# Kernel tuning notes

Measured on AMD Instinct MI355X. Metric: run time of the kernel, lower is better.

Reference implementation:

```python
"""Two-layer bidirectional hybrid encoder trunk.

Layer 0 (even): pre-RMSNorm -> one combined q/k/v projection whose columns are
partitioned between mixer A (LongNet-style dilated sliding-window attention,
8 heads, ALiBi) and mixer B (NATTEN-style 2-D neighbourhood attention, 8 heads,
learned 2-D relative position bias); head outputs concatenated -> one output
projection -> residual add; then pre-RMSNorm SwiGLU FFN -> residual add.
Layer 1 (odd): pre-RMSNorm -> differential attention (8 heads, ALiBi on both
maps, learned lambda, per-head RMSNorm) -> output projection -> residual add;
then pre-RMSNorm SwiGLU FFN -> residual add. Final RMSNorm.

Input  x: (BATCH, SEQ, D_MODEL) float32.  Output: (BATCH, SEQ, D_MODEL).
"""
import math
import jax, jax.numpy as jnp
from jax import lax
import numpy as np

D_MODEL = 1024
BATCH = 16
SEQ = 4096
DEPTH = 2

HEAD_DIM = 64
N_HEADS_A = 8
N_HEADS_B = 8
W_A = N_HEADS_A * HEAD_DIM
W_B = N_HEADS_B * HEAD_DIM
DILATED_PAIRS = ((128, 1), (512, 4), (2048, 16))
DSW_BLOCK = 64
GRID_W = 64
NA_ROWS = 8
NA_COLS = 16
NA_COL_BLOCK = 16
NA_COL_REGION = NA_COL_BLOCK + NA_COLS
N_HEADS_C = D_MODEL // (2 * HEAD_DIM)
DIFF_BLOCK = 128
D_FF = -(-8 * D_MODEL // (3 * 256)) * 256
RMS_EPS = 1e-6
SUBLN_EPS = 1e-5


def rmsnorm(x, g, eps=RMS_EPS):
    xf = x.astype(jnp.float32)
    y = xf * lax.rsqrt(jnp.mean(xf * xf, axis=-1, keepdims=True) + eps)
    return (y * g.astype(jnp.float32)).astype(x.dtype)


def alibi_slopes(n):
    return jnp.exp2(-8.0 * jnp.arange(1, n + 1, dtype=jnp.float32) / n)


def lambda_init_fn(layer):
    return 0.8 - 0.6 * math.exp(-0.3 * layer)


def swiglu(h, w_gate, w_up, w_down):
    return (jax.nn.silu(h @ w_gate) * (h @ w_up)) @ w_down


def dilated_window_branch(q, k, v, slopes, window, dilation):
    """q,k,v: (B,H,T,Dh) float32. Each query t attends to t + j*dilation for
    |j| <= window/(2*dilation). Returns normalised output (B,H,T,Dh) and the
    log softmax denominator (B,H,T)."""
    B, H, T, Dh = q.shape
    half = window // (2 * dilation)
    L = T // dilation
    nb = -(-L // DSW_BLOCK)
    Lq = nb * DSW_BLOCK
    K = DSW_BLOCK + 2 * half

    def strided(a):
        return a.reshape(B, H, L, dilation, Dh).transpose(0, 1, 3, 2, 4)

    qs = jnp.pad(strided(q), ((0, 0), (0, 0), (0, 0), (0, Lq - L), (0, 0)))
    kpad = ((0, 0), (0, 0), (0, 0), (half, Lq - L + half), (0, 0))
    ks = jnp.pad(strided(k), kpad)
    vs = jnp.pad(strided(v), kpad)
    key_idx = np.arange(nb)[:, None] * DSW_BLOCK + np.arange(K)[None, :]
    kb = ks[:, :, :, key_idx, :]
    vb = vs[:, :, :, key_idx, :]
    qb = qs.reshape(B, H, dilation, nb, DSW_BLOCK, Dh)
    off = np.arange(K)[None, :] - half - np.arange(DSW_BLOCK)[:, None]
    key_j = key_idx - half
    valid = ((np.abs(off)[None] <= half)
             & (key_j[:, None, :] >= 0) & (key_j[:, None, :] < L))
    s = jnp.einsum('bhrnqd,bhrnkd->bhrnqk', qb, kb) * (HEAD_DIM ** -0.5)
    dist = (np.abs(off) * dilation).astype(np.float32)
    s = s - (slopes[:, None, None] * dist[None])[None, :, None, None]
    s = jnp.where(valid[None, None, None], s, -jnp.inf)
    m = jnp.max(s, axis=-1, keepdims=True)
    p = jnp.exp(s - m)
    l = jnp.sum(p, axis=-1, keepdims=True)
    o = jnp.einsum('bhrnqk,bhrnkd->bhrnqd', p, vb) / l
    lse = (m + jnp.log(l))[..., 0]
    o = o.reshape(B, H, dilation, Lq, Dh)[:, :, :, :L].transpose(0, 1, 3, 2, 4).reshape(B, H, T, Dh)
    lse = lse.reshape(B, H, dilation, Lq)[..., :L].transpose(0, 1, 3, 2).reshape(B, H, T)
    return o, lse


def dilated_mixture_attention(q, k, v):
    """LongNet mixture: branches combined weighted by their softmax denominators."""
    H = q.shape[1]
    slopes = alibi_slopes(H)
    outs, lses = [], []
    for window, dilation in DILATED_PAIRS:
        o, lse = dilated_window_branch(q, k, v, slopes, window, dilation)
        outs.append(o)
        lses.append(lse)
    wts = jax.nn.softmax(jnp.stack(lses, axis=0), axis=0)
    y = wts[0][..., None] * outs[0]
    for i in range(1, len(outs)):
        y = y + wts[i][..., None] * outs[i]
    return y


def neighborhood_attention(q, k, v, rpb):
    """q,k,v: (B,H,T,Dh) float32 on a (ROWS, GRID_W) grid; rpb: (H, 2*NA_ROWS-1, 2*NA_COLS-1).
    Each token attends to its clamped kh x NA_COLS neighbourhood."""
    B, H, T, Dh = q.shape
    rows = T // GRID_W
    kh = min(NA_ROWS, rows)
    n_cb = GRID_W // NA_COL_BLOCK
    qg = q.reshape(B, H, rows, GRID_W, Dh)
    kg = k.reshape(B, H, rows, GRID_W, Dh)
    vg = v.reshape(B, H, rows, GRID_W, Dh)
    cb_start = np.clip(np.arange(n_cb) * NA_COL_BLOCK - NA_COLS // 2, 0, GRID_W - NA_COL_REGION)
    key_cols = cb_start[:, None] + np.arange(NA_COL_REGION)[None, :]
    q_cols = np.arange(GRID_W).reshape(n_cb, NA_COL_BLOCK)
    wc = np.clip(q_cols - NA_COLS // 2, 0, GRID_W - NA_COLS)[..., None]
    kc = key_cols[:, None, :]
    col_valid = (kc >= wc) & (kc < wc + NA_COLS)
    col_bias_idx = np.clip(kc - q_cols[..., None] + NA_COLS - 1, 0, 2 * NA_COLS - 2)
    scale = HEAD_DIM ** -0.5

    def row_step(r):
        rs = jnp.clip(r - kh // 2, 0, rows - kh)
        k_rows = lax.dynamic_slice_in_dim(kg, rs, kh, axis=2)
        v_rows = lax.dynamic_slice_in_dim(vg, rs, kh, axis=2)
        q_row = lax.dynamic_index_in_dim(qg, r, axis=2, keepdims=False)
        k_blk = k_rows[:, :, :, key_cols, :]
        v_blk = v_rows[:, :, :, key_cols, :]
        q_blk = q_row.reshape(B, H, n_cb, NA_COL_BLOCK, Dh)
        s = jnp.einsum('bhcqd,bhrckd->bhcqrk', q_blk, k_blk) * scale
        row_idx = (rs + jnp.arange(kh) - r + NA_ROWS - 1)[None, None, :, None]
        bias = rpb[:, row_idx, col_bias_idx[:, :, None, :]]
        s = s + bias[None].astype(jnp.float32)
        s = jnp.where(col_valid[:, :, None, :], s, -jnp.inf)
        p = jax.nn.softmax(s.reshape(B, H, n_cb, NA_COL_BLOCK, kh * NA_COL_REGION), axis=-1)
        p = p.reshape(s.shape)
        o = jnp.einsum('bhcqrk,bhrckd->bhcqd', p, v_blk)
        return o.reshape(B, H, GRID_W, Dh)

    out = lax.map(row_step, jnp.arange(rows))
    return out.transpose(1, 2, 0, 3, 4).reshape(B, H, T, Dh)


def differential_attention(q, k, v, lam):
    """q,k: (B,H,2,T,Dh); v: (B,H,T,2Dh) float32. Dense bidirectional, ALiBi on both maps."""
    B, H, _, T, Dh = q.shape
    slopes = alibi_slopes(H)
    nq = T // DIFF_BLOCK
    q_blocks = q.reshape(B, H, 2, nq, DIFF_BLOCK, Dh).transpose(3, 0, 1, 2, 4, 5)
    kpos = jnp.arange(T)
    scale = Dh ** -0.5

    def block(args):
        qb, start = args
        s = jnp.einsum('bhiqd,bhikd->bhiqk', qb, k) * scale
        qpos = start + jnp.arange(DIFF_BLOCK)
        dist = jnp.abs(qpos[:, None] - kpos[None, :]).astype(jnp.float32)
        s = s - (slopes[:, None, None] * dist[None])[None, :, None]
        p = jax.nn.softmax(s, axis=-1)
        a = p[:, :, 0] - lam * p[:, :, 1]
        return jnp.einsum('bhqk,bhkd->bhqd', a, v)

    out = lax.map(block, (q_blocks, jnp.arange(nq) * DIFF_BLOCK))
    return out.transpose(1, 2, 0, 3, 4).reshape(B, H, T, 2 * Dh)


def even_mixer(h, w_in, w_out, rpb):
    B, T, _ = h.shape
    proj = (h @ w_in).astype(jnp.float32)
    cuts = np.cumsum([W_A, W_A, W_A, W_B, W_B])
    qa, ka, va, qb, kb, vb = jnp.split(proj, cuts, axis=-1)

    def heads(a):
        return a.reshape(B, T, -1, HEAD_DIM).transpose(0, 2, 1, 3)

    ya = dilated_mixture_attention(heads(qa), heads(ka), heads(va))
    yb = neighborhood_attention(heads(qb), heads(kb), heads(vb), rpb)
    y = jnp.concatenate([ya, yb], axis=1).transpose(0, 2, 1, 3).reshape(B, T, W_A + W_B)
    return y.astype(h.dtype) @ w_out


def odd_mixer(h, w_qkv, w_out, lam_q1, lam_k1, lam_q2, lam_k2, subln, layer):
    B, T, _ = h.shape
    proj = (h @ w_qkv).astype(jnp.float32)
    q, k, v = jnp.split(proj, 3, axis=-1)
    q = q.reshape(B, T, N_HEADS_C, 2, HEAD_DIM).transpose(0, 2, 3, 1, 4)
    k = k.reshape(B, T, N_HEADS_C, 2, HEAD_DIM).transpose(0, 2, 3, 1, 4)
    v = v.reshape(B, T, N_HEADS_C, 2 * HEAD_DIM).transpose(0, 2, 1, 3)
    lam_init = lambda_init_fn(layer)
    f32 = jnp.float32
    lam = (jnp.exp(jnp.sum(lam_q1.astype(f32) * lam_k1.astype(f32)))
           - jnp.exp(jnp.sum(lam_q2.astype(f32) * lam_k2.astype(f32))) + lam_init)
    y = differential_attention(q, k, v, lam)
    y = rmsnorm(y, subln, SUBLN_EPS) * (1.0 - lam_init)
    y = y.transpose(0, 2, 1, 3).reshape(B, T, N_HEADS_C * 2 * HEAD_DIM)
    return y.astype(h.dtype) @ w_out


def setup_inputs(seed: int = 0) -> dict:
    key = jax.random.key(seed)
    ks = jax.random.split(key, 24)
    f32 = jnp.float32

    def w(k, shape, fan_in):
        return jax.random.normal(k, shape, f32) * fan_in ** -0.5

    def gain(k, n):
        return 1.0 + 0.02 * jax.random.normal(k, (n,), f32)

    D = D_MODEL
    WC = N_HEADS_C * 2 * HEAD_DIM
    return {
        "x": jax.random.normal(ks[0], (BATCH, SEQ, D), f32),
        "a0_norm": gain(ks[1], D),
        "a0_w_in": w(ks[2], (D, 3 * W_A + 3 * W_B), D),
        "a0_w_out": w(ks[3], (W_A + W_B, D), W_A + W_B),
        "a0_rpb": 0.1 * jax.random.normal(ks[4], (N_HEADS_B, 2 * NA_ROWS - 1, 2 * NA_COLS - 1), f32),
        "f0_norm": gain(ks[5], D),
        "f0_w_gate": w(ks[6], (D, D_FF), D),
        "f0_w_up": w(ks[7], (D, D_FF), D),
        "f0_w_down": w(ks[8], (D_FF, D), D_FF),
        "a1_norm": gain(ks[9], D),
        "a1_w_qkv": w(ks[10], (D, 3 * WC), D),
        "a1_w_out": w(ks[11], (WC, D), WC),
        "a1_lam_q1": 0.1 * jax.random.normal(ks[12], (HEAD_DIM,), f32),
        "a1_lam_k1": 0.1 * jax.random.normal(ks[13], (HEAD_DIM,), f32),
        "a1_lam_q2": 0.1 * jax.random.normal(ks[14], (HEAD_DIM,), f32),
        "a1_lam_k2": 0.1 * jax.random.normal(ks[15], (HEAD_DIM,), f32),
        "a1_subln": gain(ks[16], 2 * HEAD_DIM),
        "f1_norm": gain(ks[17], D),
        "f1_w_gate": w(ks[18], (D, D_FF), D),
        "f1_w_up": w(ks[19], (D, D_FF), D),
        "f1_w_down": w(ks[20], (D_FF, D), D_FF),
        "final_norm": gain(ks[21], D),
    }


def reference(x, a0_norm, a0_w_in, a0_w_out, a0_rpb, f0_norm, f0_w_gate, f0_w_up, f0_w_down,
              a1_norm, a1_w_qkv, a1_w_out, a1_lam_q1, a1_lam_k1, a1_lam_q2, a1_lam_k2, a1_subln,
              f1_norm, f1_w_gate, f1_w_up, f1_w_down, final_norm):
    ffn_params = [(f0_norm, f0_w_gate, f0_w_up, f0_w_down),
                  (f1_norm, f1_w_gate, f1_w_up, f1_w_down)]
    for layer in range(DEPTH):
        if layer % 2 == 0:
            x = x + even_mixer(rmsnorm(x, a0_norm), a0_w_in, a0_w_out, a0_rpb)
        else:
            x = x + odd_mixer(rmsnorm(x, a1_norm), a1_w_qkv, a1_w_out,
                              a1_lam_q1, a1_lam_k1, a1_lam_q2, a1_lam_k2, a1_subln, layer)
        g, wg, wu, wd = ffn_params[layer]
        x = x + swiglu(rmsnorm(x, g), wg, wu, wd)
    return rmsnorm(x, final_norm)
```

## Files before the change

### kernel.hip

```cpp
#include <hip/hip_runtime.h>
#include <hip/hip_cooperative_groups.h>
#include <cstdio>
#include <cstdint>
namespace cg = cooperative_groups;
#ifndef MK_DUP_MASK
#define MK_DUP_MASK 0x0
#endif
#ifndef MK_ONE_LAUNCH
#define MK_ONE_LAUNCH 1
#endif
namespace pg8 {
#define PG8_LAS __attribute__((address_space(3)))
typedef unsigned short bf16_t;
typedef short bf16x8 __attribute__((ext_vector_type(8)));
typedef float f32x4 __attribute__((ext_vector_type(4)));
typedef unsigned u32x4 __attribute__((ext_vector_type(4)));
constexpr int BM = 256, BK = 64, HALF = 128, HTB = HALF * BK * 2  , STAGE_BYTES = 8 * HTB, NXCD = 8, WGM = 8;

__host__ __device__ __forceinline__ int lds_byte(int r, int c) { const int st = (r >> 4) * 2 + (c >> 5), rr = r & 15, cc = c & 31, ob = rr * 64 + cc * 2; return st * 1024 + (ob ^ (((ob >> 9) & 1) << 5)); }
__host__ __device__ __forceinline__ void stage_rc(int b, int& R, int& C) { const int st = b / 1024, sb = b % 1024, swz = sb ^ (((sb >> 9) & 1) << 5); R = (st >> 1) * 16 + swz / 64; C = (st & 1) * 32 + (swz % 64) / 2; }
__host__ __device__ __forceinline__ int perm32(int rho) { const int n = rho >> 4, i = rho & 15; return 8 * (i >> 2) + 4 * n + (i & 3); }

struct Unit { int pm, pn; };
struct Gemm { const bf16_t* A; const bf16_t* Bt; int M, N, K; };
// ... 86 lines not shown
            PG8_WAIT_V(8); PG8_WAIT_L(0); PG8_BAR; PG8_MMA(1, 0, At, B0); PG8_MMA(1, 1, At, B1); PG8_BAR; PG8_SCHED;
            } else {
            PG8_LDB(B0, 0, 0); PG8_SCHED; PG8_LDA(At, 0, 0); PG8_STAGE(PG8_SA(1, 1), a1 + hstep, voffA);
            PG8_WAIT_L(8); PG8_BAR; PG8_WAIT_L(0); PG8_MMA(0, 0, At, B0); PG8_BAR; PG8_SCHED;
            PG8_LDB(B1, 0, 1); PG8_STAGE(PG8_SB(0, 0), b2, voffB);
            PG8_BAR; PG8_WAIT_L(0); PG8_MMA(0, 1, At, B1); PG8_BAR;
            PG8_LDA(At, 0, 1); PG8_STAGE(PG8_SA(0, 0), a2, voffA);
            PG8_BAR; PG8_WAIT_L(0); PG8_MMA(1, 0, At, B0); PG8_BAR; PG8_SCHED;
            PG8_STAGE(PG8_SB(0, 1), b2 + hstep, voffB);
            PG8_WAIT_V(6); PG8_BAR; PG8_MMA(1, 1, At, B1); PG8_BAR;
            PG8_LDB(B0, 1, 0); PG8_SCHED; PG8_LDA(At, 1, 0); PG8_STAGE(PG8_SA(0, 1), a2 + hstep, voffA);
            PG8_WAIT_L(8); PG8_BAR; PG8_WAIT_L(0); PG8_MMA(0, 0, At, B0); PG8_BAR; PG8_SCHED;
            PG8_LDB(B1, 1, 1); PG8_STAGE(PG8_SB(1, 0), b3, voffB);
            PG8_BAR; PG8_WAIT_L(0); PG8_MMA(0, 1, At, B1); PG8_BAR;
            PG8_LDA(At, 1, 1); PG8_STAGE(PG8_SA(1, 0), a3, voffA);
            PG8_BAR; PG8_WAIT_L(0); PG8_MMA(1, 0, At, B0); PG8_BAR; PG8_SCHED;
            PG8_STAGE(PG8_SB(1, 1), b3 + hstep, voffB);
            PG8_WAIT_V(6); PG8_BAR; PG8_MMA(1, 1, At, B1); PG8_BAR;
            }
        }
        if constexpr (ALIGN_EPI) { if (wr == 0) PG8_BAR; }
        if constexpr (!Epi::AFTER_DRAIN) { E(acc, cur, wr, wc, fr, fq); S.done(cur); }
        if (!has_next) break;
#pragma unroll
        for (int a = 0; a < 2; ++a)
#pragma unroll
            for (int b = 0; b < 2; ++b)
#pragma unroll
                for (int m = 0; m < 4; ++m)
#pragma unroll
                    for (int n = 0; n < 2; ++n) acc[a][b][m][n] = (f32x4){0.f, 0.f, 0.f, 0.f};
        cur = nxt; cA = nA; cB = nB; ++ui;
        if constexpr (ALIGN_EPI) { if (wr == 1) PG8_BAR; }
    }
    PG8_WAIT_V(0);
    if constexpr (!ALIGN_EPI) { if (wr == 0) PG8_BAR; }
    PG8_BAR;
    if constexpr (Epi::AFTER_DRAIN) { E.fused(acc, cur, wr, wc, fr, fq, lds, wid, lane); S.done(cur); }
#undef PG8_SA
#undef PG8_SB
#undef PG8_STAGE
#undef PG8_LDA
#undef PG8_LDB
#undef PG8_MMA
#undef PG8_WAIT_V
#undef PG8_WAIT_L
#undef PG8_BAR
#undef PG8_SCHED
}
}

constexpr int BATCH = 16, T = 4096, D = 1024, M = BATCH * T, NQKV = 3072, FF = 2816, NGU = 2 * FF;
constexpr float RMS_EPS = 1e-6f, SUBLN_EPS = 1e-5f;
constexpr float LOG2E = 1.4426950408889634f;
constexpr float QSCALE = 0.125f * LOG2E;
constexpr float LAM_INIT = 0.35550906f;

#define LAS __attribute__((address_space(3)))
typedef unsigned short bf16_t;
typedef short bf16x8 __attribute__((ext_vector_type(8)));
typedef short s16x4 __attribute__((ext_vector_type(4)));
typedef float f32x4 __attribute__((ext_vector_type(4)));
typedef float f32x16 __attribute__((ext_vector_type(16)));
typedef unsigned u32x4 __attribute__((ext_vector_type(4)));
typedef unsigned u32x2 __attribute__((ext_vector_type(2)));

__device__ __forceinline__ unsigned cvtpk(float lo, float hi) { unsigned r; asm volatile("v_cvt_pk_bf16_f32 %0, %1, %2" : "=v"(r) : "v"(lo), "v"(hi)); return r; }
__device__ __forceinline__ float sx(float v, int mask, int lane) { return __int_as_float(__builtin_amdgcn_ds_bpermute((lane ^ mask) << 2, __float_as_int(v))); }
__device__ __forceinline__ float bf2f(unsigned short u) { return __uint_as_float((unsigned)u << 16); }

namespace pg8 {
__device__ __forceinline__ float row_rs(const float* ss, int row, int fq, int fr) {
#ifdef TRIV_EPI
    return 1.0f;
#endif
    const f32x4 a = *(const f32x4*)(ss + (size_t)row * 16 + 4 * fq);
    float s = (a[0] + a[1]) + (a[2] + a[3]);
    const int ln = fq * 16 + fr; s += sx(s, 16, ln); s += sx(s, 32, ln);
    return 1.0f / sqrtf(s * (1.0f / D) + RMS_EPS);
}
struct EpiScaleBf16 {
    static constexpr bool PERM = true, AFTER_DRAIN = false;
    bf16_t* O; int ldc; const float* ss; unsigned qmask;
    __device__ __forceinline__ void operator()(const f32x4 (&acc)[2][2][4][2], const Unit& u, int wr, int wc, int fr, int fq) const {
        const int row0 = u.pm * BM + wr * 64 + fr, col0 = u.pn * BM + wc * 32 + 8 * fq;
        const float qs = ((qmask >> u.pn) & 1u) ? QSCALE : 1.0f;
#pragma unroll
        for (int ai = 0; ai < 2; ++ai)
#pragma unroll
            for (int m = 0; m < 4; ++m) { const int row = row0 + ai * HALF + m * 16; const float rs = row_rs(ss, row, fq, fr) * qs;
                bf16_t* rowp = O + (size_t)row * ldc + col0;
#pragma unroll
                for (int bj = 0; bj < 2; ++bj) { const f32x4 v0 = acc[ai][bj][m][0] * rs, v1 = acc[ai][bj][m][1] * rs;
                    u32x4 w; w.x = cvt_pk_bf16(v0[0], v0[1]); w.y = cvt_pk_bf16(v0[2], v0[3]); w.z = cvt_pk_bf16(v1[0], v1[1]); w.w = cvt_pk_bf16(v1[2], v1[3]);
                    *(u32x4*)(rowp + bj * HALF) = w; }
                if (m & 1) asm volatile("" ::: "memory"); }
    }
};
struct EpiSwiGLU {
    static constexpr bool PERM = true, AFTER_DRAIN = false;
    bf16_t* H; const float* ss;
    __device__ __forceinline__ void operator()(const f32x4 (&acc)[2][2][4][2], const Unit& u, int wr, int wc, int fr, int fq) const {
        const int row0 = u.pm * BM + wr * 64 + fr, col0 = u.pn * HALF + wc * 32 + 8 * fq;
#pragma unroll
        for (int ai = 0; ai < 2; ++ai)
#pragma unroll
            for (int m = 0; m < 4; ++m) { const int row = row0 + ai * HALF + m * 16; const float rs = row_rs(ss, row, fq, fr);
                float o[8];
#pragma unroll
                for (int n = 0; n < 2; ++n)
#pragma unroll
                    for (int e = 0; e < 4; ++e) { const float g = acc[ai][0][m][n][e] * rs, up = acc[ai][1][m][n][e] * rs;
                        o[n * 4 + e] = g * __builtin_amdgcn_rcpf(1.0f + __builtin_amdgcn_exp2f(-g * LOG2E)) * up; }
                u32x4 w; w.x = cvt_pk_bf16(o[0], o[1]); w.y = cvt_pk_bf16(o[2], o[3]); w.z = cvt_pk_bf16(o[4], o[5]); w.w = cvt_pk_bf16(o[6], o[7]);
                *(u32x4*)(H + (size_t)row * FF + col0) = w;
                if (m & 1) asm volatile("" ::: "memory"); }
    }
};
struct EpiResid {
    static constexpr bool PERM = true, AFTER_DRAIN = false;
    const float* bf; float* of; bf16_t* hi; bf16_t* lo; float* ss;
    __device__ __forceinline__ void operator()(const f32x4 (&acc)[2][2][4][2], const Unit& u, int wr, int wc, int fr, int fq) const {
        const int row0 = u.pm * BM + wr * 64 + fr, col0 = u.pn * BM + wc * 32 + 8 * fq;
#pragma unroll
        for (int ai = 0; ai < 2; ++ai)
#pragma unroll
            for (int m = 0; m < 4; ++m) { const int row = row0 + ai * HALF + m * 16; const size_t off = (size_t)row * D + col0; float sq = 0.f;
#pragma unroll
                for (int bj = 0; bj < 2; ++bj) { const size_t o2 = off + bj * HALF; f32x4 v0, v1;
                    if (bf) { v0 = *(const f32x4*)(bf + o2); v1 = *(const f32x4*)(bf + o2 + 4); }
                    else { const u32x4 h = *(const u32x4*)(hi + o2), l = *(const u32x4*)(lo + o2);
                        v0[0] = __uint_as_float(h.x << 16) + __uint_as_float(l.x << 16); v0[1] = __uint_as_float(h.x & 0xffff0000u) + __uint_as_float(l.x & 0xffff0000u);
                        v0[2] = __uint_as_float(h.y << 16) + __uint_as_float(l.y << 16); v0[3] = __uint_as_float(h.y & 0xffff0000u) + __uint_as_float(l.y & 0xffff0000u);
                        v1[0] = __uint_as_float(h.z << 16) + __uint_as_float(l.z << 16); v1[1] = __uint_as_float(h.z & 0xffff0000u) + __uint_as_float(l.z & 0xffff0000u);
                        v1[2] = __uint_as_float(h.w << 16) + __uint_as_float(l.w << 16); v1[3] = __uint_as_float(h.w & 0xffff0000u) + __uint_as_float(l.w & 0xffff0000u); }
                    v0 = v0 + acc[ai][bj][m][0]; v1 = v1 + acc[ai][bj][m][1];
                    if (of) { *(f32x4*)(of + o2) = v0; *(f32x4*)(of + o2 + 4) = v1; }
                    else { u32x4 w; w.x = cvt_pk_bf16(v0[0], v0[1]); w.y = cvt_pk_bf16(v0[2], v0[3]); w.z = cvt_pk_bf16(v1[0], v1[1]); w.w = cvt_pk_bf16(v1[2], v1[3]);
                        u32x4 r; r.x = cvt_pk_bf16(v0[0] - __uint_as_float(w.x << 16), v0[1] - __uint_as_float(w.x & 0xffff0000u)); r.y = cvt_pk_bf16(v0[2] - __uint_as_float(w.y << 16), v0[3] - __uint_as_float(w.y & 0xffff0000u));
                        r.z = cvt_pk_bf16(v1[0] - __uint_as_float(w.z << 16), v1[1] - __uint_as_float(w.z & 0xffff0000u)); r.w = cvt_pk_bf16(v1[2] - __uint_as_float(w.w << 16), v1[3] - __uint_as_float(w.w & 0xffff0000u));
                        *(u32x4*)(hi + o2) = w; *(u32x4*)(lo + o2) = r; }
                    sq += ((v0[0] * v0[0] + v0[1] * v0[1]) + (v0[2] * v0[2] + v0[3] * v0[3])) + ((v1[0] * v1[0] + v1[1] * v1[1]) + (v1[2] * v1[2] + v1[3] * v1[3])); }
                { const int ln = fq * 16 + fr; sq += sx(sq, 16, ln); sq += sx(sq, 32, ln); }
                if (fq == 0) ss[(size_t)row * 16 + u.pn * 4 + wc] = sq;
                asm volatile("" ::: "memory"); }
    }
};
}

namespace at {
constexpr float THR = 8.0f;
__device__ __forceinline__ int crow(int r, int hi) { return (r & 3) + 8 * (r >> 2) + 4 * hi; }
template <int NB> __device__ __forceinline__ int v_st(int k, int c) { const int kk = (k & ~0xC) | ((k & 4) << 1) | ((k & 8) >> 1); return ((kk >> 3) * NB + (c >> 5)) * 512 + ((kk & 7) * 32 + (c & 31)) * 2; }
__device__ __forceinline__ int v_rd_base(int lane) { return ((lane & 3) << 3) | (((lane >> 2) & 3) << 6) | (((lane >> 4) & 1) << 5) | (((lane >> 5) & 1) << 8); }
template <int NB> constexpr int v_rd_off(int d0, int ks, int half) { return d0 * 512 + ks * (NB * 1024) + half * (NB * 512); }
template <int OFF> __device__ __forceinline__ s16x4 tr_read(int vb) { s16x4 r; asm volatile("ds_read_b64_tr_b16 %0, %1 offset:%2" : "=&v"(r) : "v"(vb), "i"(OFF) : "memory"); return r; }
template <int NB, int D0> __device__ __forceinline__ void pv_one(f32x16& od, int vb, bf16x8 pa0, bf16x8 pa1, bf16x8 pa2, bf16x8 pa3) {
    const s16x4 l0 = tr_read<v_rd_off<NB>(D0, 0, 0)>(vb), h0 = tr_read<v_rd_off<NB>(D0, 0, 1)>(vb), l1 = tr_read<v_rd_off<NB>(D0, 1, 0)>(vb), h1 = tr_read<v_rd_off<NB>(D0, 1, 1)>(vb);
    const s16x4 l2 = tr_read<v_rd_off<NB>(D0, 2, 0)>(vb), h2 = tr_read<v_rd_off<NB>(D0, 2, 1)>(vb), l3 = tr_read<v_rd_off<NB>(D0, 3, 0)>(vb), h3 = tr_read<v_rd_off<NB>(D0, 3, 1)>(vb);
    asm volatile("s_waitcnt lgkmcnt(0)" ::: "memory"); __builtin_amdgcn_sched_barrier(0);
#define AT_PK(L, H) (bf16x8){L[0], L[1], L[2], L[3], H[0], H[1], H[2], H[3]}
    od = __builtin_amdgcn_mfma_f32_32x32x16_bf16(pa0, AT_PK(l0, h0), od, 0, 0, 0);
    od = __builtin_amdgcn_mfma_f32_32x32x16_bf16(pa1, AT_PK(l1, h1), od, 0, 0, 0);
    od = __builtin_amdgcn_mfma_f32_32x32x16_bf16(pa2, AT_PK(l2, h2), od, 0, 0, 0);
    od = __builtin_amdgcn_mfma_f32_32x32x16_bf16(pa3, AT_PK(l3, h3), od, 0, 0, 0);
#undef AT_PK
}
__device__ __forceinline__ float slope_of(int h) { return __builtin_amdgcn_exp2f(-(float)(h + 1)); }

constexpr int L_SCR = 65536, L_TBL = 67584, L_X = 69632;

struct Ptrs { const bf16_t* qkv; bf16_t* att; bf16_t* obr; float* lse; const float* rpb; const float* subln; float lam; const float* kn; };

struct PolDil {
    static constexpr int W = 64, KIND = 0;
    int b, h, br, dil, res, qs0, tlo, thi; float nsl;
    __device__ __forceinline__ void init(int u) {
        br = u >> 11; const int v = u & 2047, sub = v & 15, bh = v >> 4; b = bh >> 3; h = bh & 7;
        dil = br == 0 ? 1 : (br == 1 ? 4 : 16); const int L = T / dil, nqb = L / 256;
// ... 184 lines not shown
        if (hi == 0) X.lse[(size_t)P.br * ((size_t)M * 8) + P.qtok(wid, r32) * 8 + P.h] = m_reg + __builtin_amdgcn_logf(l_reg);
    } else if constexpr (Pol::KIND == 1) {
#pragma unroll
        for (int r = 0; r < 16; ++r) { const long tok = P.qtok(wid, crow(r, hi));
#pragma unroll
            for (int d = 0; d < NB; ++d) X.att[tok * D + 512 + P.h * 64 + d * 32 + r32] = (bf16_t)(cvtpk(o[d][r] * rli[r], 0.f) & 0xffffu); }
    } else {
        LAS float* XB = (LAS float*)(lds + L_X);
        if (wid >= 4) {
#pragma unroll
            for (int r = 0; r < 16; ++r) { const int row = 32 * (wid & 3) + crow(r, hi);
#pragma unroll
                for (int d = 0; d < NB; ++d) XB[row * 128 + d * 32 + r32] = X.lam * o[d][r] * rli[r]; }
        }
        __syncthreads();
        if (wid < 4) {
#pragma unroll
            for (int r = 0; r < 16; ++r) { const int row = 32 * wid + crow(r, hi); float s = 0.f;
#pragma unroll
                for (int d = 0; d < NB; ++d) { const float y = o[d][r] * rli[r] - XB[row * 128 + d * 32 + r32]; o[d][r] = y; s += y * y; }
                s += sx(s, 1, lane); s += sx(s, 2, lane); s += sx(s, 4, lane); s += sx(s, 8, lane); s += sx(s, 16, lane);
                const float rs = (1.0f - LAM_INIT) / sqrtf(s * (1.0f / 128.f) + SUBLN_EPS);
                const long tok = P.qtok(wid, crow(r, hi));
#pragma unroll
                for (int d = 0; d < NB; ++d) X.att[tok * D + P.h * 128 + d * 32 + r32] = (bf16_t)(cvtpk(o[d][r] * rs * X.subln[d * 32 + r32], 0.f) & 0xffffu); }
        }
        __syncthreads();
    }
}

template <class Pol> __device__ __forceinline__ void attn_unit(const Pol& P, LAS unsigned char* lds, const Ptrs& X) { bf16x8 z0_ = {}, z1_ = {}, z2_ = {}, z3_ = {}, z4_ = {}, z5_ = {}; attn_unit(P, lds, X, z0_, z1_, z2_, z3_, z4_, z5_, false, P, false); }
typedef __bf16 bf16x2_t __attribute__((ext_vector_type(2)));
typedef float f32x2_t __attribute__((ext_vector_type(2)));
__device__ __forceinline__ unsigned pk2(float lo, float hi) { const f32x2_t v = {lo, hi}; return __builtin_bit_cast(unsigned, __builtin_convertvector(v, bf16x2_t)); }
__device__ __forceinline__ s16x4 trb(const LAS unsigned char* p) { return __builtin_amdgcn_ds_read_tr16_b64_v4i16((LAS s16x4*)p); }
template <int D0> __device__ __forceinline__ void pv_blk(f32x16& od, const LAS unsigned char* vb, bf16x8 pa0, bf16x8 pa1, bf16x8 pa2, bf16x8 pa3) {
    constexpr int NB = 4;
    const s16x4 l0 = trb(vb + v_rd_off<NB>(D0, 0, 0)), h0 = trb(vb + v_rd_off<NB>(D0, 0, 1)), l1 = trb(vb + v_rd_off<NB>(D0, 1, 0)), h1 = trb(vb + v_rd_off<NB>(D0, 1, 1));
    const s16x4 l2 = trb(vb + v_rd_off<NB>(D0, 2, 0)), h2 = trb(vb + v_rd_off<NB>(D0, 2, 1)), l3 = trb(vb + v_rd_off<NB>(D0, 3, 0)), h3 = trb(vb + v_rd_off<NB>(D0, 3, 1));
#define AT_PK(L, H) (bf16x8){L[0], L[1], L[2], L[3], H[0], H[1], H[2], H[3]}
    od = __builtin_amdgcn_mfma_f32_32x32x16_bf16(pa0, AT_PK(l0, h0), od, 0, 0, 0);
    od = __builtin_amdgcn_mfma_f32_32x32x16_bf16(pa1, AT_PK(l1, h1), od, 0, 0, 0);
    od = __builtin_amdgcn_mfma_f32_32x32x16_bf16(pa2, AT_PK(l2, h2), od, 0, 0, 0);
    od = __builtin_amdgcn_mfma_f32_32x32x16_bf16(pa3, AT_PK(l3, h3), od, 0, 0, 0);
#undef AT_PK
}
constexpr int DF_SCR = 98304;
__device__ __forceinline__ void diff_unit(const PolDiff& P, LAS unsigned char* lds, const Ptrs& X) {
    constexpr int W = 128, NB = 4, CH = 2, KBYTES = 64 * W * 2, VBYTES = KBYTES, NT = T / 64;
    int tid_ = threadIdx.x; asm volatile("" : "+v"(tid_));
    const int tid = tid_, wid = __builtin_amdgcn_readfirstlane(tid >> 6), lane = tid & 63, r32 = lane & 31, hi = lane >> 5;
    LAS unsigned char* K_lds = lds; LAS unsigned char* V_lds = lds + 3 * KBYTES;
    LAS float* li_l = (LAS float*)(lds + DF_SCR) + wid * 64;
    LAS unsigned* flag = (LAS unsigned*)(lds + DF_SCR + 8 * 256);
    const bf16_t* qkv = X.qkv;
    bf16x8 qr[4];
    { const bf16_t* qp = qkv + P.qtok(wid, r32) * NQKV + P.qcol(wid) + hi * 8;
#pragma unroll
      for (int d0 = 0; d0 < 4; ++d0) qr[d0] = *(const bf16x8*)(qp + d0 * 16); }
    const int kfb = P.kfrag(wid) * 2;
    int gko, gvo;
    { const int row = 4 * wid + (lane >> 4), c = (lane & 15) ^ (row & 7); gko = row * NQKV + P.kcol0() + 8 * c; }
    { const int sidx = 2 * wid + (lane >> 5), kk = 8 * (sidx >> 2) + ((lane & 31) >> 2), k = (kk & ~0xC) | ((kk & 4) << 1) | ((kk & 8) >> 1), c = 32 * (sidx & 3) + 8 * (lane & 3);
      gvo = k * NQKV + P.vcol0() + c; }
    const bf16_t* gtile = qkv + (long)P.b * T * NQKV;
    const LAS unsigned char* krd = K_lds + r32 * (W * 2);
    const LAS unsigned char* vrd = V_lds + v_rd_base(lane);
    if (tid == 0) flag[0] = 0u;
    int t_lo, n_tiles;
    { float q2 = 0.f;
#pragma unroll
      for (int d0 = 0; d0 < 4; ++d0)
#pragma unroll
          for (int e = 0; e < 8; ++e) { const float f = bf2f((unsigned short)qr[d0][e]); q2 = fmaf(f, f, q2); }
      q2 += sx(q2, 32, lane);
#pragma unroll
      for (int o_ = 1; o_ < 32; o_ <<= 1) q2 = fmaxf(q2, sx(q2, o_, lane));
      if (lane == 0) li_l[0] = q2;
      __syncthreads();
      float qm1 = 0.f, qm2 = 0.f;
#pragma unroll
      for (int w_ = 0; w_ < 4; ++w_) { qm1 = fmaxf(qm1, ((LAS float*)(lds + DF_SCR))[w_ * 64]); qm2 = fmaxf(qm2, ((LAS float*)(lds + DF_SCR))[(w_ + 4) * 64]); }
      qm1 = sqrtf(qm1) * 1.01f; qm2 = sqrtf(qm2) * 1.01f;
      const float* kn = X.kn + ((P.b * 8 + P.h) * 2) * 64;
      const float sb = fmaxf(qm1 * kn[lane], qm2 * kn[64 + lane]);
      const int i0u = 128 * P.qb;
      const int dist = lane < 2 * P.qb ? i0u - (64 * lane + 63) : (lane > 2 * P.qb + 1 ? 64 * lane - (i0u + 127) : 0);
      const bool visit = sb + P.nsl * (float)dist > -152.f;
      const unsigned long long mask = __ballot(visit) | (3ull << (2 * P.qb));
      int lo = __builtin_ctzll(mask), hi_t = 63 - __builtin_clzll(mask);
      if (((hi_t - lo + 1) & 1) != 0) { if (lo > 0) --lo; else ++hi_t; }
      if (hi_t - lo + 1 < 4) { if (lo > 1) lo -= 2; else hi_t += 2; }
      t_lo = __builtin_amdgcn_readfirstlane(lo); n_tiles = __builtin_amdgcn_readfirstlane(hi_t - lo + 1);
      __syncthreads();
    }
#define DF_TL(k) ((k) < 2 ? 2 * P.qb + (k) : (t_lo + (k) - 2 < 2 * P.qb ? t_lo + (k) - 2 : t_lo + (k)))
#define DF_GLDS(k, rb) do { const bf16_t* g_ = gtile + (long)(64 * DF_TL(k)) * NQKV; _Pragma("unroll") for (int i_ = 0; i_ < 2; ++i_) { \
        __builtin_amdgcn_global_load_lds((const unsigned*)(g_ + gko + i_ * (32 * NQKV)), (LAS unsigned*)(K_lds + (rb) * KBYTES + (wid + 8 * i_) * 1024), 16, 0, 0); \
        __builtin_amdgcn_global_load_lds((const unsigned*)(g_ + gvo + i_ * (32 * NQKV)), (LAS unsigned*)(V_lds + (rb) * VBYTES + (wid + 8 * i_) * 1024), 16, 0, 0); } } while (0)
#define DF_QK(p0, p1, rb) do { const LAS unsigned char* Kb_ = krd + (rb) * KBYTES; \
        _Pragma("unroll") for (int d0 = 0; d0 < 4; ++d0) { const int sw_ = (kfb + (d0 * 16 + hi * 8) * 2) ^ ((r32 & 7) << 4); \
            const bf16x8 b0_ = *(const LAS bf16x8*)(Kb_ + sw_); const bf16x8 b1_ = *(const LAS bf16x8*)(Kb_ + 32 * (W * 2) + sw_); \
            p0 = __builtin_amdgcn_mfma_f32_32x32x16_bf16(b0_, qr[d0], p0, 0, 0, 0); p1 = __builtin_amdgcn_mfma_f32_32x32x16_bf16(b1_, qr[d0], p1, 0, 0, 0); } } while (0)
#define DF_KRD(b0v, b1v, rb, d0) do { const LAS unsigned char* Kb_ = krd + (rb) * KBYTES; const int sw_ = (kfb + ((d0) * 16 + hi * 8) * 2) ^ ((r32 & 7) << 4); \
        b0v = *(const LAS bf16x8*)(Kb_ + sw_); b1v = *(const LAS bf16x8*)(Kb_ + 32 * (W * 2) + sw_); } while (0)
#define DF_KMM(p0, p1, b0v, b1v, d0) do { p0 = __builtin_amdgcn_mfma_f32_32x32x16_bf16(b0v, qr[d0], p0, 0, 0, 0); p1 = __builtin_amdgcn_mfma_f32_32x32x16_bf16(b1v, qr[d0], p1, 0, 0, 0); } while (0)
#define DF_QK1(p0, p1, rb, d0) do { const LAS unsigned char* Kb_ = krd + (rb) * KBYTES; const int sw_ = (kfb + ((d0) * 16 + hi * 8) * 2) ^ ((r32 & 7) << 4); \
        const bf16x8 b0_ = *(const LAS bf16x8*)(Kb_ + sw_); const bf16x8 b1_ = *(const LAS bf16x8*)(Kb_ + 32 * (W * 2) + sw_); \
        p0 = __builtin_amdgcn_mfma_f32_32x32x16_bf16(b0_, qr[d0], p0, 0, 0, 0); p1 = __builtin_amdgcn_mfma_f32_32x32x16_bf16(b1_, qr[d0], p1, 0, 0, 0); } while (0)
#define DF_SUM16(p) ((((p[0] + p[1]) + (p[2] + p[3])) + ((p[4] + p[5]) + (p[6] + p[7]))) + (((p[8] + p[9]) + (p[10] + p[11])) + ((p[12] + p[13]) + (p[14] + p[15]))))
#define DF_EXP_H(pp, b8) do { _Pragma("unroll") for (int r = 0; r < 8; ++r) pp[(b8) + r] = __builtin_amdgcn_exp2f(pp[(b8) + r]); } while (0)
#define DF_EXP_A(p0, p1) do { _Pragma("unroll") for (int r = 0; r < 16; ++r) p0[r] = __builtin_amdgcn_exp2f(p0[r]); _Pragma("unroll") for (int r = 0; r < 8; ++r) p1[r] = __builtin_amdgcn_exp2f(p1[r]); } while (0)
#define DF_FINISH(p0, p1) do { _Pragma("unroll") for (int r = 8; r < 16; ++r) p1[r] = __builtin_amdgcn_exp2f(p1[r]); \
        float ps_ = 0.f; _Pragma("unroll") for (int r = 0; r < 16; ++r) ps_ += p0[r] + p1[r]; l_reg += ps_; \
        DF_PK4(p0, 0, pa0); DF_PK4(p0, 8, pa1); DF_PK4(p1, 0, pa2); DF_PK4(p1, 8, pa3); } while (0)
#define DF_PK4(PP, BASE, OUT) do { unsigned a0 = pk2(PP[BASE + 0], PP[BASE + 1]), a1 = pk2(PP[BASE + 2], PP[BASE + 3]); \
    unsigned b0_ = pk2(PP[BASE + 4], PP[BASE + 5]), b1_ = pk2(PP[BASE + 6], PP[BASE + 7]); \
    auto r0_ = __builtin_amdgcn_permlane32_swap(a0, b0_, false, false); auto r1_ = __builtin_amdgcn_permlane32_swap(a1, b1_, false, false); \
    u32x4 w_ = {r0_[0], r1_[0], r0_[1], r1_[1]}; OUT = *reinterpret_cast<bf16x8*>(&w_); } while (0)
#define DF_PV(rb) do { const LAS unsigned char* vb_ = vrd + (rb) * VBYTES; pv_blk<0>(o[0], vb_, pa0, pa1, pa2, pa3); pv_blk<1>(o[1], vb_, pa0, pa1, pa2, pa3); \
        pv_blk<2>(o[2], vb_, pa0, pa1, pa2, pa3); pv_blk<3>(o[3], vb_, pa0, pa1, pa2, pa3); } while (0)
#define DF_HALF(c0, c1, q0, q1, j, LOADS) do { \
        DF_KRD(ka0, ka1, rc, 0); if (LOADS) DF_GLDS((j) + 1, rn); __builtin_amdgcn_sched_barrier(0);     \
        { float ps0_ = 0.f, ps1_ = 0.f; \
          DF_KRD(kb0, kb1, rc, 1); DF_KMM(c0, c1, ka0, ka1, 0); DF_EXP_H(q1, 8); __builtin_amdgcn_sched_barrier(0); \
          DF_KRD(ka0, ka1, rc, 2); DF_KMM(c0, c1, kb0, kb1, 1); ps0_ = DF_SUM16(q0); DF_PK4(q0, 0, pa0); __builtin_amdgcn_sched_barrier(0); \
          DF_KRD(kb0, kb1, rc, 3); DF_KMM(c0, c1, ka0, ka1, 2); ps1_ = DF_SUM16(q1); DF_PK4(q0, 8, pa1); __builtin_amdgcn_sched_barrier(0); \
          DF_KMM(c0, c1, kb0, kb1, 3); l_reg += ps0_ + ps1_; DF_PK4(q1, 0, pa2); DF_PK4(q1, 8, pa3); __builtin_amdgcn_sched_barrier(0); } \
        { const LAS unsigned char* vb_ = vrd + rp * VBYTES; \
          pv_blk<0>(o[0], vb_, pa0, pa1, pa2, pa3); DF_EXP_H(c0, 0); __builtin_amdgcn_sched_barrier(0); \
          pv_blk<1>(o[1], vb_, pa0, pa1, pa2, pa3); DF_EXP_H(c0, 8); __builtin_amdgcn_sched_barrier(0); \
          pv_blk<2>(o[2], vb_, pa0, pa1, pa2, pa3); DF_EXP_H(c1, 0); if (LOADS) P.cinit_off<0>(q0, DF_TL((j) + 1), wid, r32, hi); __builtin_amdgcn_sched_barrier(0); \
          pv_blk<3>(o[3], vb_, pa0, pa1, pa2, pa3); if (LOADS) P.cinit_off<1>(q1, DF_TL((j) + 1), wid, r32, hi); __builtin_amdgcn_sched_barrier(0); } \
        __syncthreads(); { const int t_ = rp; rp = rc; rc = rn; rn = t_; } } while (0)
    float l_reg = 0.f; f32x16 o[NB];
#pragma unroll
    for (int d = 0; d < NB; ++d) o[d] = f32x16{};
    f32x16 pA0, pA1, pB0, pB1; bf16x8 pa0, pa1, pa2, pa3, ka0, ka1, kb0, kb1;
    int rp = 2, rc = 0, rn = 1;
    DF_GLDS(0, 0); DF_GLDS(1, 1); __syncthreads();
    P.cinit_abs<0>(pA0, DF_TL(0), wid, r32, hi); P.cinit_abs<1>(pA1, DF_TL(0), wid, r32, hi); DF_QK(pA0, pA1, 0); DF_EXP_A(pA0, pA1);
    P.cinit_abs<0>(pB0, DF_TL(1), wid, r32, hi); P.cinit_abs<1>(pB1, DF_TL(1), wid, r32, hi);
    rp = 0; rc = 1; rn = 2;
    { int j = 1;
      do { DF_HALF(pB0, pB1, pA0, pA1, j, true);
           DF_HALF(pA0, pA1, pB0, pB1, j + 1, true); j += 2; } while (j + 2 < n_tiles); }
    DF_HALF(pB0, pB1, pA0, pA1, n_tiles - 1, false);
    DF_FINISH(pB0, pB1); DF_PV(rp);
#undef DF_GLDS
#undef DF_TL
#undef DF_QK
#undef DF_EXP_A
#undef DF_QK1
#undef DF_KRD
#undef DF_KMM
#undef DF_SUM16
#undef DF_EXP_H
#undef DF_FINISH
#undef DF_PK4
#undef DF_PV
#undef DF_HALF
    int tid2_ = threadIdx.x; asm volatile("" : "+v"(tid2_));
    const int lane2 = tid2_ & 63, r32b = lane2 & 31, hib = lane2 >> 5;
    { auto rr = __builtin_amdgcn_permlane32_swap(__float_as_uint(l_reg), __float_as_uint(l_reg), false, false);
      l_reg = __uint_as_float(rr[0]) + __uint_as_float(rr[1]); }
    const bool bad = !(l_reg > 7.9e-31f && l_reg < 1.2e30f);
    if (__any(bad) && lane2 == 0) flag[0] = 1u;
    __syncthreads();
// ... 121 lines not shown
    asm volatile("s_waitcnt lgkmcnt(0)" ::: "memory");
    const int c = lane & 7;
    const int ob = mode == 0 ? n0 : 256 * (n0 >> 7) + 128 * (mode - 1) + (n0 & 127);
#pragma unroll
    for (int j = 0; j < 4; ++j) { const int n = (lane >> 3) + 8 * j; const LAS float* s = scr + (8 * c) * 33 + n;
        u32x4 o; o.x = cvtpk(s[0 * 33], s[1 * 33]); o.y = cvtpk(s[2 * 33], s[3 * 33]); o.z = cvtpk(s[4 * 33], s[5 * 33]); o.w = cvtpk(s[6 * 33], s[7 * 33]);
        *(u32x4*)(WT + (size_t)(ob + n) * K + k0 + 8 * c) = o; }
    asm volatile("s_waitcnt lgkmcnt(0)" ::: "memory");
}

__global__ void __launch_bounds__(512, 2) mk_fwd(Args a) {
    extern __shared__ __attribute__((aligned(16))) unsigned char lds_raw[];
    LAS unsigned char* lds = (LAS unsigned char*)lds_raw;
    cg::grid_group grid = cg::this_grid();
    { volatile LAS unsigned* st_ = (volatile LAS unsigned*)(lds + LDS_BYTES - 64); if (threadIdx.x < 2) st_[threadIdx.x] = 0u; }
    __syncthreads();
    const XcdBarrier bar = xcd_barrier_post((unsigned*)(a.ws + WS_BAR), (volatile LAS unsigned*)(lds + LDS_BYTES - 64));
    if (a.ph_lo < 0) grid.sync();
    const int wave = __builtin_amdgcn_readfirstlane((int)threadIdx.x >> 6);
    const int G = gridDim.x, gw = blockIdx.x * 8 + wave, NGW = G * 8;
    unsigned char* ws = a.ws;
    float* ss = (float*)(ws + WS_SS); float* lse = (float*)(ws + WS_LSE);
    bf16_t* xb = (bf16_t*)(ws + WS_XB); bf16_t* att = (bf16_t*)(ws + WS_ATT); bf16_t* obr = (bf16_t*)(ws + WS_OBR);
    bf16_t* qkv = (bf16_t*)(ws + WS_QKV); bf16_t* hb = (bf16_t*)(ws + WS_H);

#ifdef MK_PROBE_SYNCS
    for (int i_ = 0; i_ < MK_PROBE_SYNCS; ++i_) xcd_barrier(bar);
#endif
    for (int ph = a.ph_lo; ph < a.ph_hi; ++ph)
    for (int rep = 0; rep <= ((MK_DUP_MASK >> ph) & 1); ++rep) {
        if (ph == 0) {
            int tq_ = threadIdx.x; asm volatile("" : "+v"(tq_)); const int lane = tq_ & 63;
            LAS float* scr = (LAS float*)(lds + wave * 16384);
            constexpr int I_IN = 16 * 96, I_O = 16 * 32, I_G = 16 * 88, I_D = 44 * 32, I_L = I_IN + I_O + 2 * I_G + I_D;
            for (int it = gw; it < 2 * I_L; it += NGW) {
                const int l = it / I_L; int r = it % I_L; unsigned char* wl = ws + WS_W + (size_t)l * WS_WL;
                const float* an = a.in[l ? I_A1N : I_A0N]; const float* fn = a.in[l ? I_F1N : I_F0N];
                if (r < I_IN) { transpose_item(a.in[l ? I_A1QKV : I_A0IN], an, D, NQKV, (bf16_t*)(wl + WO_IN), 0, scr, r, lane); continue; } r -= I_IN;
                if (r < I_O) { transpose_item(a.in[l ? I_A1OUT : I_A0OUT], nullptr, D, D, (bf16_t*)(wl + WO_O), 0, scr, r, lane); continue; } r -= I_O;
                if (r < I_G) { transpose_item(a.in[l ? I_F1G : I_F0G], fn, D, FF, (bf16_t*)(wl + WO_GU), 1, scr, r, lane); continue; } r -= I_G;
                if (r < I_G) { transpose_item(a.in[l ? I_F1U : I_F0U], fn, D, FF, (bf16_t*)(wl + WO_GU), 2, scr, r, lane); continue; } r -= I_G;
                transpose_item(a.in[l ? I_F1D : I_F0D], nullptr, FF, D, (bf16_t*)(wl + WO_D), 0, scr, r, lane);
            }
            const float* x = a.in[I_X];
            for (int m = gw; m < M; m += 2 * NGW) {
                const f32x4* xr0 = (const f32x4*)(x + (size_t)m * D) + lane; const f32x4* xr1 = (const f32x4*)(x + (size_t)(m + NGW) * D) + lane; f32x4 v0[4], v1[4];
#pragma unroll
                for (int j = 0; j < 4; ++j) { v0[j] = xr0[64 * j]; v1[j] = xr1[64 * j]; }
                float s0 = 0.f, s1 = 0.f;
#pragma unroll
                for (int j = 0; j < 4; ++j) { s0 += (v0[j][0] * v0[j][0] + v0[j][1] * v0[j][1]) + (v0[j][2] * v0[j][2] + v0[j][3] * v0[j][3]);
                                              s1 += (v1[j][0] * v1[j][0] + v1[j][1] * v1[j][1]) + (v1[j][2] * v1[j][2] + v1[j][3] * v1[j][3]); }
                s0 = wave_sum(s0, lane); s1 = wave_sum(s1, lane);
                u32x2* o0 = (u32x2*)(xb + (size_t)m * D) + lane; u32x2* o1 = (u32x2*)(xb + (size_t)(m + NGW) * D) + lane;
#pragma unroll
                for (int j = 0; j < 4; ++j) { u32x2 w; w.x = cvtpk(v0[j][0], v0[j][1]); w.y = cvtpk(v0[j][2], v0[j][3]); o0[64 * j] = w;
                                              u32x2 z; z.x = cvtpk(v1[j][0], v1[j][1]); z.y = cvtpk(v1[j][2], v1[j][3]); o1[64 * j] = z; }
                if (lane < 16) { ss[(size_t)m * 16 + lane] = lane == 0 ? s0 : 0.f; ss[(size_t)(m + NGW) * 16 + lane] = lane == 0 ? s1 : 0.f; }
            }
        } else if (ph == 13) {
            int tq_ = threadIdx.x; asm volatile("" : "+v"(tq_)); const int lane = tq_ & 63;
            const float* g = a.in[I_FN];
            f32x4 gg[4];
#pragma unroll
            for (int j = 0; j < 4; ++j) gg[j] = ((const f32x4*)g)[lane + 64 * j];
            for (int m = gw; m < M; m += 2 * NGW) {
                f32x4* xr0 = (f32x4*)(a.out + (size_t)m * D) + lane; f32x4* xr1 = (f32x4*)(a.out + (size_t)(m + NGW) * D) + lane; f32x4 v0[4], v1[4];
#pragma unroll
                for (int j = 0; j < 4; ++j) { v0[j] = xr0[64 * j]; v1[j] = xr1[64 * j]; }
                float s0 = 0.f, s1 = 0.f;
#pragma unroll
                for (int j = 0; j < 4; ++j) { s0 += (v0[j][0] * v0[j][0] + v0[j][1] * v0[j][1]) + (v0[j][2] * v0[j][2] + v0[j][3] * v0[j][3]);
                                              s1 += (v1[j][0] * v1[j][0] + v1[j][1] * v1[j][1]) + (v1[j][2] * v1[j][2] + v1[j][3] * v1[j][3]); }
                s0 = wave_sum(s0, lane); s1 = wave_sum(s1, lane);
                const float rs0 = 1.0f / sqrtf(s0 * (1.0f / D) + RMS_EPS), rs1 = 1.0f / sqrtf(s1 * (1.0f / D) + RMS_EPS);
#pragma unroll
                for (int j = 0; j < 4; ++j) { xr0[64 * j] = v0[j] * rs0 * gg[j]; xr1[64 * j] = v1[j] * rs1 * gg[j]; }
            }
        } else {
            const int l = (ph - 1) / 6, s = (ph - 1) % 6;
            unsigned char* wl = ws + WS_W + (size_t)l * WS_WL;
            if (s == 0) {
                pg8::Gemm g{xb, (const bf16_t*)(wl + WO_IN), M, NQKV, D}; pg8::StaticOrder S; S.init(M, NQKV, G, (int)blockIdx.x);
                pg8::EpiScaleBf16 E{qkv, NQKV, ss, l == 0 ? 0xC3u : 0xFu};
#ifndef SKIP_G1
                pg8::gemm_phase<pg8::EpiScaleBf16, pg8::StaticOrder, true, true>(lds, g, S, E);
#endif
            } else if (s == 1) {
                at::Ptrs X{qkv, att, obr, lse, a.in[I_RPB], a.in[I_SUBLN], 0.f, (const float*)(ws + WS_KN)};
                if (l == 0) {
                    const int vc0 = ((int)blockIdx.x & 7) * (G >> 3) + ((int)blockIdx.x >> 3);
#ifndef SKIP_NAT
                    for (int u = vc0; u < 2048; u += G) { at::PolNat P; P.init(u); at::attn_unit(P, lds, X); }
#endif
#ifndef SKIP_DIL
                    { bf16x8 pq0 = {}, pq1 = {}, pq2 = {}, pq3 = {}, pk_ = {}, pv_ = {}; bool have = false;
                      for (int u = 2048 + vc0; u < 8192; u += G) { at::PolDil P, Pn; P.init(u - 2048); const bool hasn = u + G < 8192; if (hasn) Pn.init(u + G - 2048); else Pn = P;
                          at::attn_unit(P, lds, X, pq0, pq1, pq2, pq3, pk_, pv_, have, Pn, hasn); have = hasn; } }
#endif
                } else {
                    int tq_ = threadIdx.x; asm volatile("" : "+v"(tq_)); const int lane = tq_ & 63;
                    float* kn = (float*)(ws + WS_KN);
                    for (int it = gw; it < 16 * 8 * 64; it += NGW) {
                        const int t = it & 63, hh = (it >> 6) & 7, bb = it >> 9;
                        const bf16_t* kp = qkv + ((size_t)bb * T + 64 * t + (lane >> 4)) * NQKV + 1024 + hh * 128 + (lane & 15) * 8;
                        bf16x8 v[16];
#pragma unroll
                        for (int i = 0; i < 16; ++i) v[i] = *(const bf16x8*)(kp + (size_t)(4 * i) * NQKV);
                        float mx = 0.f;
#pragma unroll
                        for (int i = 0; i < 16; ++i) { float k2 = 0.f;
#pragma unroll
                            for (int e = 0; e < 8; ++e) { const float f = bf2f((unsigned short)v[i][e]); k2 = fmaf(f, f, k2); }
                            k2 += sx(k2, 1, lane); k2 += sx(k2, 2, lane); k2 += sx(k2, 4, lane);
                            mx = fmaxf(mx, k2); }
                        mx = fmaxf(mx, sx(mx, 16, lane)); mx = fmaxf(mx, sx(mx, 32, lane));
                        if ((lane & 55) == 0) kn[((bb * 8 + hh) * 2 + (lane >> 3)) * 64 + t] = sqrtf(mx) * 1.001f;
                    }
                }
            } else if (s == 2) {
                if (l == 0) {
                    int tq_ = threadIdx.x; asm volatile("" : "+v"(tq_)); const int lane = tq_ & 63;
                    const int hd = lane >> 3;
                    for (int m0 = gw; m0 < M; m0 += 2 * NGW) {
                        float L[2][3]; bf16x8 ov[2][3];
#pragma unroll
                        for (int r = 0; r < 2; ++r) { const size_t m = (size_t)m0 + (size_t)r * NGW;
#pragma unroll
                            for (int i = 0; i < 3; ++i) { L[r][i] = lse[(size_t)i * M * 8 + m * 8 + hd]; ov[r][i] = *(const bf16x8*)(obr + (size_t)i * M * 512 + m * 512 + lane * 8); } }
#pragma unroll
                        for (int r = 0; r < 2; ++r) { const size_t m = (size_t)m0 + (size_t)r * NGW;
                            const float mx = fmaxf(L[r][0], fmaxf(L[r][1], L[r][2]));
                            float w0 = __builtin_amdgcn_exp2f(L[r][0] - mx), w1 = __builtin_amdgcn_exp2f(L[r][1] - mx), w2 = __builtin_amdgcn_exp2f(L[r][2] - mx);
                            const float inv = 1.0f / (w0 + w1 + w2); w0 *= inv; w1 *= inv; w2 *= inv;
                            float y[8];
#pragma unroll
                            for (int e = 0; e < 8; ++e) y[e] = w0 * bf2f((unsigned short)ov[r][0][e]) + w1 * bf2f((unsigned short)ov[r][1][e]) + w2 * bf2f((unsigned short)ov[r][2][e]);
                            u32x4 w; w.x = cvtpk(y[0], y[1]); w.y = cvtpk(y[2], y[3]); w.z = cvtpk(y[4], y[5]); w.w = cvtpk(y[6], y[7]);
                            *(u32x4*)(att + m * D + lane * 8) = w; }
                    }
                } else {
                    float d1 = 0.f, d2 = 0.f;
                    for (int i = 0; i < 64; ++i) { d1 += a.in[I_LQ1][i] * a.in[I_LK1][i]; d2 += a.in[I_LQ2][i] * a.in[I_LK2][i]; }
                    at::Ptrs X{qkv, att, obr, lse, a.in[I_RPB], a.in[I_SUBLN], 0.f, (const float*)(ws + WS_KN)};
                    X.lam = __int_as_float(__builtin_amdgcn_readfirstlane(__float_as_int(__expf(d1) - __expf(d2) + LAM_INIT)));
#ifndef SKIP_DIFF
                    for (int u = blockIdx.x; u < 4096; u += G) { at::PolDiff P; P.init(u); at::diff_unit(P, lds, X); }
#endif
                }
            } else if (s == 3 || s == 5) {
                const bool dn = s == 5;
                pg8::Gemm g{dn ? hb : att, (const bf16_t*)(wl + (dn ? WO_D : WO_O)), M, D, dn ? FF : D}; pg8::StaticOrder S; S.init(M, D, G, (int)blockIdx.x);
                pg8::EpiResid E{(l == 0 && !dn) ? a.in[I_X] : nullptr, (l == 1 && dn) ? a.out : nullptr, xb, (bf16_t*)(ws + WS_OBR)  , ss};
#ifndef SKIP_G2
                pg8::gemm_phase<pg8::EpiResid, pg8::StaticOrder, true, true>(lds, g, S, E);
#endif
            } else {
                pg8::Gemm g{xb, (const bf16_t*)(wl + WO_GU), M, NGU, D}; pg8::StaticOrder S; S.init(M, NGU, G, (int)blockIdx.x);
                pg8::EpiSwiGLU E{hb, ss};
#ifndef SKIP_G3
                pg8::gemm_phase<pg8::EpiSwiGLU, pg8::StaticOrder, true, true>(lds, g, S, E);
#endif
            }
        }
        if ((ph + 1 < a.ph_hi || rep < ((MK_DUP_MASK >> ph) & 1))) xcd_barrier(bar);
    }
}

extern "C" void kernel_launch(void* const* d_in, const int* in_sizes, int n_in, void* d_out, int out_size, void* d_ws, size_t ws_size, hipStream_t stream) {
    static int grid = 0;
    if (grid == 0) {
        if (n_in != 22 || in_sizes[0] != M * D || out_size != M * D || ws_size < WS_END) { fprintf(stderr, "kernel_launch: unexpected shapes (n_in %d, in0 %d, out %d, ws %zu)\n", n_in, n_in > 0 ? in_sizes[0] : -1, out_size, ws_size); grid = -1; return; }
        int dev = 0, cus = 0, per_cu = 0;
        hipGetDevice(&dev); hipDeviceGetAttribute(&cus, hipDeviceAttributeMultiprocessorCount, dev);
        if (hipFuncSetAttribute((const void*)mk_fwd, hipFuncAttributeMaxDynamicSharedMemorySize, LDS_BYTES) != hipSuccess) { fprintf(stderr, "kernel_launch: hipFuncSetAttribute failed\n"); grid = -1; return; }
        hipOccupancyMaxActiveBlocksPerMultiprocessor(&per_cu, (const void*)mk_fwd, 512, LDS_BYTES);
        (void)hipGetLastError();
        if (per_cu < 1) { fprintf(stderr, "kernel_launch: occupancy query says %d blocks/CU\n", per_cu); per_cu = 1; }
        grid = cus * 1;
    }
    if (grid < 0) return;
    Args a{};
    for (int i = 0; i < 22; ++i) a.in[i] = (const float*)d_in[i];
    a.out = (float*)d_out; a.ws = (unsigned char*)d_ws;
#if MK_ONE_LAUNCH
    if (hipMemsetAsync((char*)d_ws + WS_BAR, 0, WS_BAR_BYTES, stream) != hipSuccess) { fprintf(stderr, "kernel_launch: memset of the barrier words failed\n"); return; }
    a.ph_lo = 0; a.ph_hi = NPH;
    void* args[] = {&a};
    hipError_t e = hipLaunchCooperativeKernel((const void*)mk_fwd, dim3(grid), dim3(512), args, LDS_BYTES, stream);
    if (e != hipSuccess) fprintf(stderr, "cooperative launch failed: %s (grid %d)\n", hipGetErrorString(e), grid);
#else
    for (int ph = 0; ph < NPH; ++ph) {
        a.ph_lo = ph; a.ph_hi = ph + 1;
        hipLaunchKernelGGL(mk_fwd, dim3(grid), dim3(512), LDS_BYTES, stream, a);
    }
#endif
}
```

Measured before the change: 5.806 ms.

## Fuse per-tile key-norm maxima into QKV GEMM epilogue and drop separate pass

New measurement: 5.788 ms. Within noise of the previous version (-0.3%).

```diff
diff --git a/kernel.hip b/kernel.hip
--- a/kernel.hip
+++ b/kernel.hip
@@ -192,9 +192,13 @@
 struct EpiScaleBf16 {
     static constexpr bool PERM = true, AFTER_DRAIN = false;
     bf16_t* O; int ldc; const float* ss; unsigned qmask;
+    float* kn2;
     __device__ __forceinline__ void operator()(const f32x4 (&acc)[2][2][4][2], const Unit& u, int wr, int wc, int fr, int fq) const {
         const int row0 = u.pm * BM + wr * 64 + fr, col0 = u.pn * BM + wc * 32 + 8 * fq;
         const float qs = ((qmask >> u.pn) & 1u) ? QSCALE : 1.0f;
+        const bool kt = kn2 != nullptr && u.pn >= 4 && u.pn < 8;
+        const int ln = fq * 16 + fr;
+        float km[2][2] = {{0.f, 0.f}, {0.f, 0.f}};
 #pragma unroll
         for (int ai = 0; ai < 2; ++ai)
 #pragma unroll
@@ -203,8 +207,23 @@
 #pragma unroll
                 for (int bj = 0; bj < 2; ++bj) { const f32x4 v0 = acc[ai][bj][m][0] * rs, v1 = acc[ai][bj][m][1] * rs;
                     u32x4 w; w.x = cvt_pk_bf16(v0[0], v0[1]); w.y = cvt_pk_bf16(v0[2], v0[3]); w.z = cvt_pk_bf16(v1[0], v1[1]); w.w = cvt_pk_bf16(v1[2], v1[3]);
-                    *(u32x4*)(rowp + bj * HALF) = w; }
+                    *(u32x4*)(rowp + bj * HALF) = w;
+                    if (kt) { float s8 = 0.f;
+#pragma unroll
+                        for (int e = 0; e < 4; ++e) { const unsigned ww = e == 0 ? w.x : (e == 1 ? w.y : (e == 2 ? w.z : w.w)); const float lo_ = __uint_as_float(ww << 16), hi_ = __uint_as_float(ww & 0xffff0000u);
+                            s8 = fmaf(lo_, lo_, s8); s8 = fmaf(hi_, hi_, s8); }
+                        s8 += sx(s8, 16, ln); s8 += sx(s8, 32, ln);
+                        km[ai][bj] = fmaxf(km[ai][bj], s8); } }
                 if (m & 1) asm volatile("" ::: "memory"); }
+        if (kt) {
+#pragma unroll
+            for (int ai = 0; ai < 2; ++ai)
+#pragma unroll
+                for (int bj = 0; bj < 2; ++bj) { float v = km[ai][bj];
+                    v = fmaxf(v, sx(v, 1, ln)); v = fmaxf(v, sx(v, 2, ln)); v = fmaxf(v, sx(v, 4, ln)); v = fmaxf(v, sx(v, 8, ln));
+                    const int rt = u.pm * BM + ai * HALF + wr * 64, bb = rt >> 12, tile = (rt & 4095) >> 6, head = (u.pn - 4) * 2 + bj;
+                    if (ln == 0) kn2[((((bb * 8 + head) * 2 + (wc >> 1)) * 64 + tile) << 1) + (wc & 1)] = v; }
+        }
     }
 };
 struct EpiSwiGLU {
@@ -555,8 +574,9 @@
 #pragma unroll
       for (int w_ = 0; w_ < 4; ++w_) { qm1 = fmaxf(qm1, ((LAS float*)(lds + DF_SCR))[w_ * 64]); qm2 = fmaxf(qm2, ((LAS float*)(lds + DF_SCR))[(w_ + 4) * 64]); }
       qm1 = sqrtf(qm1) * 1.01f; qm2 = sqrtf(qm2) * 1.01f;
-      const float* kn = X.kn + ((P.b * 8 + P.h) * 2) * 64;
-      const float sb = fmaxf(qm1 * kn[lane], qm2 * kn[64 + lane]);
+      const float* kn = X.kn + ((P.b * 8 + P.h) * 2) * 128;
+      const float k1_ = sqrtf(kn[2 * lane] + kn[2 * lane + 1]) * 1.001f, k2_ = sqrtf(kn[128 + 2 * lane] + kn[128 + 2 * lane + 1]) * 1.001f;
+      const float sb = fmaxf(qm1 * k1_, qm2 * k2_);
       const int i0u = 128 * P.qb;
       const int dist = lane < 2 * P.qb ? i0u - (64 * lane + 63) : (lane > 2 * P.qb + 1 ? 64 * lane - (i0u + 127) : 0);
       const bool visit = sb + P.nsl * (float)dist > -152.f;
@@ -844,7 +864,7 @@
             unsigned char* wl = ws + WS_W + (size_t)l * WS_WL;
             if (s == 0) {
                 pg8::Gemm g{xb, (const bf16_t*)(wl + WO_IN), M, NQKV, D}; pg8::StaticOrder S; S.init(M, NQKV, G, (int)blockIdx.x);
-                pg8::EpiScaleBf16 E{qkv, NQKV, ss, l == 0 ? 0xC3u : 0xFu};
+                pg8::EpiScaleBf16 E{qkv, NQKV, ss, l == 0 ? 0xC3u : 0xFu, l == 1 ? (float*)(ws + WS_KN) : nullptr};
 #ifndef SKIP_G1
                 pg8::gemm_phase<pg8::EpiScaleBf16, pg8::StaticOrder, true, true>(lds, g, S, E);
 #endif
@@ -860,25 +880,6 @@
                       for (int u = 2048 + vc0; u < 8192; u += G) { at::PolDil P, Pn; P.init(u - 2048); const bool hasn = u + G < 8192; if (hasn) Pn.init(u + G - 2048); else Pn = P;
                           at::attn_unit(P, lds, X, pq0, pq1, pq2, pq3, pk_, pv_, have, Pn, hasn); have = hasn; } }
 #endif
-                } else {
-                    int tq_ = threadIdx.x; asm volatile("" : "+v"(tq_)); const int lane = tq_ & 63;
-                    float* kn = (float*)(ws + WS_KN);
-                    for (int it = gw; it < 16 * 8 * 64; it += NGW) {
-                        const int t = it & 63, hh = (it >> 6) & 7, bb = it >> 9;
-                        const bf16_t* kp = qkv + ((size_t)bb * T + 64 * t + (lane >> 4)) * NQKV + 1024 + hh * 128 + (lane & 15) * 8;
-                        bf16x8 v[16];
-#pragma unroll
-                        for (int i = 0; i < 16; ++i) v[i] = *(const bf16x8*)(kp + (size_t)(4 * i) * NQKV);
-                        float mx = 0.f;
-#pragma unroll
-                        for (int i = 0; i < 16; ++i) { float k2 = 0.f;
-#pragma unroll
-                            for (int e = 0; e < 8; ++e) { const float f = bf2f((unsigned short)v[i][e]); k2 = fmaf(f, f, k2); }
-                            k2 += sx(k2, 1, lane); k2 += sx(k2, 2, lane); k2 += sx(k2, 4, lane);
-                            mx = fmaxf(mx, k2); }
-                        mx = fmaxf(mx, sx(mx, 16, lane)); mx = fmaxf(mx, sx(mx, 32, lane));
-                        if ((lane & 55) == 0) kn[((bb * 8 + hh) * 2 + (lane >> 3)) * 64 + t] = sqrtf(mx) * 1.001f;
-                    }
                 }
             } else if (s == 2) {
                 if (l == 0) {
@@ -925,7 +926,7 @@
 #endif
             }
         }
-        if ((ph + 1 < a.ph_hi || rep < ((MK_DUP_MASK >> ph) & 1))) xcd_barrier(bar);
+        if ((ph + 1 < a.ph_hi || rep < ((MK_DUP_MASK >> ph) & 1)) && ph != 8) xcd_barrier(bar);
     }
 }
 
```
